# Kernel optimization log

Measured on AMD Instinct MI355X. Metric: run time of the kernel, lower is better.

Reference implementation:

```python
import jax, jax.numpy as jnp
from jax import lax

D_MODEL = 1024
BATCH = 8
SEQ = 2048
DEPTH = 2
DEC_BATCH = 32
DEC_SEQ = 64
PAST_LEN = 2048

CHUNK = 64
N_MIXERS = 2
N_GLA_LAYERS = (DEPTH + 1) // 2
N_FOX_LAYERS = DEPTH // 2

GLA_HEADS = 4
GLA_DK = D_MODEL // 2 // GLA_HEADS
GLA_DV = D_MODEL // GLA_HEADS
GLA_HK = GLA_HEADS * GLA_DK
GLA_HV = GLA_HEADS * GLA_DV
GLA_GATE_RANK = 16
GLA_GATE_TAU = 16.0
GLA_IN = 2 * GLA_HK + 2 * GLA_HV + GLA_GATE_RANK

FOX_HEADS = 16
FOX_HD = D_MODEL // FOX_HEADS
FOX_HW = FOX_HEADS * FOX_HD
FOX_IN = 3 * FOX_HW + FOX_HEADS
FOX_QBLOCK = 128
FOX_FORGET_BIAS_INIT = 3.0

D_FF = -(-8 * D_MODEL // (3 * 256)) * 256
EPS = 1e-6
MASK_VALUE = -1e30


def rmsnorm(x, g):
    xf = x.astype(jnp.float32)
    y = xf * lax.rsqrt(jnp.mean(xf * xf, axis=-1, keepdims=True) + EPS)
    return (y * g.astype(jnp.float32)).astype(x.dtype)


def swiglu(h, w_in, w_down):
    gu = h @ w_in
    gate, up = jnp.split(gu, [D_FF], axis=-1)
    return (jax.nn.silu(gate) * up) @ w_down


def gla_recurrence(q, k, v, g, s0):
    B, T = q.shape[:2]
    n = -(-T // CHUNK)
    pad = n * CHUNK - T

    def pad_t(a):
        return jnp.pad(a, ((0, 0), (0, pad), (0, 0), (0, 0)))

    def to_blocks(a):
        return a.reshape(B, n, CHUNK, a.shape[2], a.shape[3]).transpose(1, 0, 3, 2, 4)

    qc = to_blocks(pad_t(q)).astype(jnp.float32)
    kc = to_blocks(pad_t(k)).astype(jnp.float32)
    vc = to_blocks(pad_t(v)).astype(jnp.float32)
    gc = to_blocks(pad_t(g)).astype(jnp.float32)
    b = jnp.cumsum(gc, axis=3)
    b_last = b[:, :, :, -1:, :]
    qe = qc * jnp.exp(b) * (GLA_DK ** -0.5)
    ke = kc * jnp.exp(-b)
    kd = kc * jnp.exp(b_last - b)
    causal = jnp.tril(jnp.ones((CHUNK, CHUNK), dtype=bool))
    a = jnp.where(causal, jnp.einsum('nbhtd,nbhsd->nbhts', qe, ke), 0.0)
    o_intra = jnp.einsum('nbhts,nbhsv->nbhtv', a, vc)

    def step(s, xs):
        qe_c, kd_c, v_c, dec_c = xs
        o = jnp.einsum('bhtd,bhdv->bhtv', qe_c, s)
        s = s * dec_c[..., None] + jnp.einsum('bhsd,bhsv->bhdv', kd_c, v_c)
        return s, o

    s_fin, o_inter = lax.scan(step, s0.astype(jnp.float32),
                              (qe, kd, vc, jnp.exp(b_last[:, :, :, 0, :])))
    o = (o_intra + o_inter).transpose(1, 0, 3, 2, 4).reshape(B, n * CHUNK, GLA_HEADS, GLA_DV)[:, :T]
    return o.astype(q.dtype), s_fin.astype(s0.dtype)


def gla_mixer(h, s0, w_in, w_g2, b_g, norm_g, w_out):
    B, T, _ = h.shape
    proj = h @ w_in
    q, k, v, r, gl = jnp.split(proj, [GLA_HK, 2 * GLA_HK, 2 * GLA_HK + GLA_HV, 2 * GLA_HK + 2 * GLA_HV], axis=-1)
    q = q.reshape(B, T, GLA_HEADS, GLA_DK)
    k = k.reshape(B, T, GLA_HEADS, GLA_DK)
    v = v.reshape(B, T, GLA_HEADS, GLA_DV)
    g = (jax.nn.log_sigmoid((gl @ w_g2 + b_g).astype(jnp.float32)) / GLA_GATE_TAU)
    g = g.reshape(B, T, GLA_HEADS, GLA_DK)
    o, s = gla_recurrence(q, k, v, g, s0)
    o = rmsnorm(o, norm_g.reshape(GLA_HEADS, GLA_DV)).reshape(B, T, GLA_HV)
    return (o * jax.nn.silu(r)) @ w_out, s


def fox_attend(q, k, v, c_q, c_k, q_pos, k_pos):
    s = jnp.einsum('bqhd,bkhd->bhqk', q, k).astype(jnp.float32) * (FOX_HD ** -0.5)
    bias = c_q.transpose(0, 2, 1)[:, :, :, None] - c_k.transpose(0, 2, 1)[:, :, None, :]
    mask = k_pos[None, :] <= q_pos[:, None]
    p = jax.nn.softmax(jnp.where(mask, s + bias, MASK_VALUE), axis=-1)
    return jnp.einsum('bhqk,bkhd->bqhd', p.astype(v.dtype), v)


def fox_project(h, w_in, b_f):
    B, T, _ = h.shape
    proj = h @ w_in
    q, k, v, fl = jnp.split(proj, [FOX_HW, 2 * FOX_HW, 3 * FOX_HW], axis=-1)
    q = q.reshape(B, T, FOX_HEADS, FOX_HD)
    k = k.reshape(B, T, FOX_HEADS, FOX_HD)
    v = v.reshape(B, T, FOX_HEADS, FOX_HD)
    logf = jax.nn.log_sigmoid((fl + b_f).astype(jnp.float32))
    return q, k, v, logf


def fox_mixer_prompt(h, w_in, b_f, w_out):
    B, T, _ = h.shape
    q, k, v, logf = fox_project(h, w_in, b_f)
    c = jnp.cumsum(logf, axis=1)
    nb = T // FOX_QBLOCK
    qb = q.reshape(B, nb, FOX_QBLOCK, FOX_HEADS, FOX_HD).transpose(1, 0, 2, 3, 4)
    cb = c.reshape(B, nb, FOX_QBLOCK, FOX_HEADS).transpose(1, 0, 2, 3)
    pos = jnp.arange(T, dtype=jnp.int32)
    pb = pos.reshape(nb, FOX_QBLOCK)
    o = lax.map(lambda xs: fox_attend(xs[0], k, v, xs[1], c, xs[2], pos), (qb, cb, pb))
    o = o.transpose(1, 0, 2, 3, 4).reshape(B, T, FOX_HW)
    return o @ w_out, k, v, logf.astype(h.dtype)


def fox_mixer_sample(h, k_cache, v_cache, logf_cache, w_in, b_f, w_out):
    B, S, _ = h.shape
    P = k_cache.shape[1]
    q, k, v, logf = fox_project(h, w_in, b_f)
    k_all = jnp.concatenate([k_cache.astype(k.dtype), k], axis=1)
    v_all = jnp.concatenate([v_cache.astype(v.dtype), v], axis=1)
    c = jnp.cumsum(jnp.concatenate([logf_cache.astype(jnp.float32), logf], axis=1), axis=1)
    k_pos = jnp.arange(P + S, dtype=jnp.int32)
    q_pos = P + jnp.arange(S, dtype=jnp.int32)
    o = fox_attend(q, k_all, v_all, c[:, P:], c, q_pos, k_pos).reshape(B, S, FOX_HW)
    return o @ w_out, k, v, logf.astype(h.dtype)


def setup_inputs(seed: int = 0) -> dict:
    key = jax.random.key(seed)
    ks = jax.random.split(key, 24)
    nrm = lambda k, shape, scale: jax.random.normal(k, shape, jnp.float32) * scale
    return {
        "x_prompt": nrm(ks[0], (BATCH, SEQ, D_MODEL), 1.0),
        "x_sample": nrm(ks[1], (DEC_BATCH, DEC_SEQ, D_MODEL), 1.0),
        "state_gla": nrm(ks[2], (N_GLA_LAYERS, DEC_BATCH, GLA_HEADS, GLA_DK, GLA_DV), 0.5),
        "cache_fox_k": nrm(ks[3], (N_FOX_LAYERS, DEC_BATCH, PAST_LEN, FOX_HEADS, FOX_HD), 1.0),
        "cache_fox_v": nrm(ks[4], (N_FOX_LAYERS, DEC_BATCH, PAST_LEN, FOX_HEADS, FOX_HD), 1.0),
        "cache_fox_logf": jax.nn.log_sigmoid(FOX_FORGET_BIAS_INIT + nrm(ks[5], (N_FOX_LAYERS, DEC_BATCH, PAST_LEN, FOX_HEADS), 1.0)),
        "norm_mix": 1.0 + nrm(ks[6], (DEPTH, D_MODEL), 0.02),
        "gla_w_in": nrm(ks[7], (N_GLA_LAYERS, D_MODEL, GLA_IN), D_MODEL ** -0.5),
        "gla_w_g2": nrm(ks[8], (N_GLA_LAYERS, GLA_GATE_RANK, GLA_HK), GLA_GATE_RANK ** -0.5),
        "gla_b_g": nrm(ks[9], (N_GLA_LAYERS, GLA_HK), 0.1),
        "gla_norm": 1.0 + nrm(ks[10], (N_GLA_LAYERS, GLA_HV), 0.02),
        "gla_w_out": nrm(ks[11], (N_GLA_LAYERS, GLA_HV, D_MODEL), GLA_HV ** -0.5),
        "fox_w_in": nrm(ks[12], (N_FOX_LAYERS, D_MODEL, FOX_IN), D_MODEL ** -0.5),
        "fox_b_f": FOX_FORGET_BIAS_INIT + nrm(ks[13], (N_FOX_LAYERS, FOX_HEADS), 0.1),
        "fox_w_out": nrm(ks[14], (N_FOX_LAYERS, FOX_HW, D_MODEL), FOX_HW ** -0.5),
        "norm_ffn": 1.0 + nrm(ks[15], (DEPTH, D_MODEL), 0.02),
        "ffn_w_in": nrm(ks[16], (DEPTH, D_MODEL, 2 * D_FF), D_MODEL ** -0.5),
        "ffn_w_down": nrm(ks[17], (DEPTH, D_FF, D_MODEL), D_FF ** -0.5),
        "norm_final": 1.0 + nrm(ks[18], (D_MODEL,), 0.02),
    }


def reference(x_prompt, x_sample, state_gla, cache_fox_k, cache_fox_v, cache_fox_logf,
              norm_mix, gla_w_in, gla_w_g2, gla_b_g, gla_norm, gla_w_out,
              fox_w_in, fox_b_f, fox_w_out, norm_ffn, ffn_w_in, ffn_w_down, norm_final):
    xp, xs = x_prompt, x_sample
    gla_sp, gla_ss = [], []
    fox_kp, fox_vp, fox_fp, fox_ks, fox_vs, fox_fs = [], [], [], [], [], []
    for i in range(DEPTH):
        j = i // N_MIXERS
        hp = rmsnorm(xp, norm_mix[i])
        hs = rmsnorm(xs, norm_mix[i])
        if i % N_MIXERS == 0:
            s0 = jnp.zeros((xp.shape[0], GLA_HEADS, GLA_DK, GLA_DV), xp.dtype)
            op, sp = gla_mixer(hp, s0, gla_w_in[j], gla_w_g2[j], gla_b_g[j], gla_norm[j], gla_w_out[j])
            os_, ss = gla_mixer(hs, state_gla[j], gla_w_in[j], gla_w_g2[j], gla_b_g[j], gla_norm[j], gla_w_out[j])
            gla_sp.append(sp)
            gla_ss.append(ss)
        else:
            op, kp, vp, fp = fox_mixer_prompt(hp, fox_w_in[j], fox_b_f[j], fox_w_out[j])
            os_, ks_, vs_, fs_ = fox_mixer_sample(hs, cache_fox_k[j], cache_fox_v[j], cache_fox_logf[j],
                                                 fox_w_in[j], fox_b_f[j], fox_w_out[j])
            fox_kp.append(kp); fox_vp.append(vp); fox_fp.append(fp)
            fox_ks.append(ks_); fox_vs.append(vs_); fox_fs.append(fs_)
        xp = xp + op
        xs = xs + os_
        xp = xp + swiglu(rmsnorm(xp, norm_ffn[i]), ffn_w_in[i], ffn_w_down[i])
        xs = xs + swiglu(rmsnorm(xs, norm_ffn[i]), ffn_w_in[i], ffn_w_down[i])
    y_prompt = rmsnorm(xp, norm_final)
    y_sample = rmsnorm(xs, norm_final)
    gla_state_p = jnp.stack(gla_sp, axis=0)
    gla_state_s = jnp.stack(gla_ss, axis=0)
    fox_k_p = jnp.stack(fox_kp, axis=0)
    fox_v_p = jnp.stack(fox_vp, axis=0)
    fox_logf_p = jnp.stack(fox_fp, axis=0)
    fox_k_s = jnp.stack(fox_ks, axis=0)
    fox_v_s = jnp.stack(fox_vs, axis=0)
    fox_logf_s = jnp.stack(fox_fs, axis=0)
    return (y_prompt, y_sample, gla_state_p, fox_k_p, fox_v_p, fox_logf_p,
            gla_state_s, fox_k_s, fox_v_s, fox_logf_s)
```

## Files before the change

kernel.hip:

```cpp
#include <hip/hip_runtime.h>
#include <hip/hip_cooperative_groups.h>
#include <cstdio>
#include <cstdint>
#include <cmath>
namespace cg = cooperative_groups;
#define MK_MULTI 0
namespace pg8 {
#define PG8_LAS __attribute__((address_space(3)))
typedef unsigned short bf16_t;
typedef short bf16x8 __attribute__((ext_vector_type(8)));
typedef float f32x4 __attribute__((ext_vector_type(4)));
typedef unsigned u32x4 __attribute__((ext_vector_type(4)));
constexpr int BM = 256, BK = 64, HALF = 128, HTB = HALF * BK * 2  , STAGE_BYTES = 8 * HTB, NXCD = 8, WGM = 8;

__host__ __device__ __forceinline__ int lds_byte(int r, int c) { const int st = (r >> 4) * 2 + (c >> 5), rr = r & 15, cc = c & 31, ob = rr * 64 + cc * 2; return st * 1024 + (ob ^ (((ob >> 9) & 1) << 5)); }
__host__ __device__ __forceinline__ void stage_rc(int b, int& R, int& C) { const int st = b / 1024, sb = b % 1024, swz = sb ^ (((sb >> 9) & 1) << 5); R = (st >> 1) * 16 + swz / 64; C = (st & 1) * 32 + (swz % 64) / 2; }
__host__ __device__ __forceinline__ int perm32(int rho) { const int n = rho >> 4, i = rho & 15; return 8 * (i >> 2) + 4 * n + (i & 3); }

struct Unit { int pm, pn; };
struct Gemm { const bf16_t* A; const bf16_t* Bt; int M, N, K; };

struct StaticOrder {
    int nM, nN, nwg, G, c;
    __host__ __device__ void init(int M, int N, int G_, int c_) { nM = M / BM; nN = N / BM; nwg = nM * nN; G = G_; c = c_; }
// ... 164 lines not shown
__device__ __forceinline__ float bf2f(unsigned u) { return __uint_as_float(u << 16); }
__device__ __forceinline__ unsigned f2bf(float f) { unsigned u = __float_as_uint(f); return (u + 0x7fffu + ((u >> 16) & 1u)) >> 16; }
__device__ __forceinline__ unsigned pk(float lo, float hi) { return pg8::cvt_pk_bf16(lo, hi); }
__device__ __forceinline__ float wave_sum(float v) {
#pragma unroll
    for (int o = 1; o < 64; o <<= 1) v += __shfl_xor(v, o);
    return v;
}
__device__ __forceinline__ float log_sigmoid(float z) { return fminf(z, 0.f) - __logf(1.f + __expf(-fabsf(z))); }
__device__ __forceinline__ int crow(int r, int hi) { return (r & 3) + 8 * (r >> 2) + 4 * hi; }
__device__ __forceinline__ float dot4(f32x4 v) { return (v[0] * v[0] + v[1] * v[1]) + (v[2] * v[2] + v[3] * v[3]); }
#define MFMA32(a, b, c) __builtin_amdgcn_mfma_f32_32x32x16_bf16((a), (b), (c), 0, 0, 0)

#define XB_TMO      128
#define XB_XCNT(j)  (256  + 64 * (j))
#define XB_XSUB(j)  (1280 + 64 * (j))
#define XB_XGEN(j)  (2304 + 64 * (j))
#define XB_TOP      3328
#define XB_TOPGEN   3392
#define XCD_BAR_WORDS 3456
#define XB_SPIN_CAP (1u << 18)

__device__ __forceinline__ unsigned xb_ld(unsigned* p)              { return __hip_atomic_load(p, __ATOMIC_RELAXED, __HIP_MEMORY_SCOPE_AGENT); }
__device__ __forceinline__ unsigned xb_add(unsigned* p, unsigned v) { return __hip_atomic_fetch_add(p, v, __ATOMIC_RELAXED, __HIP_MEMORY_SCOPE_AGENT); }
__device__ __forceinline__ unsigned xb_xcc_id() { return (unsigned)__builtin_amdgcn_s_getreg((3 << 11) | 20) & 0xFu; }
#define XB_SPIN(cond, bar) do { unsigned _sp = 0; while (cond) { __builtin_amdgcn_s_sleep(1); \
    if ((++_sp & 255u) == 0u) { if (xb_ld(&(bar)[XB_TMO])) break; if (_sp > XB_SPIN_CAP) { atomicAdd(&(bar)[XB_TMO], 1u); break; } } } } while (0)

struct XcdBarrier {
    unsigned* bar; unsigned x;
    volatile LAS unsigned* st;
};

__device__ __forceinline__ XcdBarrier xcd_barrier_post(unsigned* bar, volatile LAS unsigned* st) {
    XcdBarrier b; b.bar = bar; b.x = xb_xcc_id(); b.st = st;
    if (threadIdx.x == 0) (void)xb_add(&bar[XB_XCNT(b.x)], 1u);
    return b;
}
__device__ __forceinline__ void xcd_barrier_complete(unsigned* bar, unsigned x, unsigned& nloc, unsigned& nx) {
    const unsigned G = gridDim.x * gridDim.y * gridDim.z;
    unsigned sum, cnt, mine, sp = 0u;
    for (;;) {
        sum = 0u; cnt = 0u; mine = 0u;
#pragma unroll
        for (unsigned j = 0; j < 16; ++j) { const unsigned c = xb_ld(&bar[XB_XCNT(j)]); sum += c; cnt += (c > 0u) ? 1u : 0u; mine = (j == x) ? c : mine; }
        if (sum == G) break;
        __builtin_amdgcn_s_sleep(1);
        if ((++sp & 255u) == 0u) { if (xb_ld(&bar[XB_TMO])) break; if (sp > XB_SPIN_CAP) { atomicAdd(&bar[XB_TMO], 1u); break; } }
    }
    nloc = mine > 0u ? mine : 1u; nx = cnt > 0u ? cnt : 1u;
}

__device__ __forceinline__ void xcd_barrier(const XcdBarrier& b) {
    asm volatile("s_waitcnt vmcnt(0)" ::: "memory");
    __syncthreads();
    if (threadIdx.x == 0) {
        unsigned* bar = b.bar;
        __builtin_amdgcn_s_waitcnt(0);
        unsigned nloc = b.st[0], nx = b.st[1];
        if (nloc == 0u) { xcd_barrier_complete(bar, b.x, nloc, nx); b.st[0] = nloc; b.st[1] = nx; }
        const unsigned old = xb_add(&bar[XB_XSUB(b.x)], 1u);
        const unsigned gen = old / nloc;
        if (old + 1u == (gen + 1u) * nloc) {
            __builtin_amdgcn_fence(__ATOMIC_RELEASE, "agent");
            asm volatile("s_waitcnt vmcnt(0)" ::: "memory");
            const unsigned og = xb_add(&bar[XB_TOP], 1u);
            const unsigned tg = og / nx;
            if (og + 1u == (tg + 1u) * nx) xb_add(&bar[XB_TOPGEN], 1u);
            else XB_SPIN(xb_ld(&bar[XB_TOPGEN]) == tg, bar);
            __builtin_amdgcn_fence(__ATOMIC_ACQUIRE, "agent");
            xb_add(&bar[XB_XGEN(b.x)], 1u);
            asm volatile("s_waitcnt vmcnt(0)" ::: "memory");
        } else {
            XB_SPIN(xb_ld(&bar[XB_XGEN(b.x)]) == gen, bar);
            __builtin_amdgcn_fence(__ATOMIC_ACQUIRE, "agent");
            asm volatile("s_waitcnt vmcnt(0)" ::: "memory");
        }
    }
    __syncthreads();
}

__device__ __forceinline__ void tr_item(const float* __restrict__ W, int K, int N, int nsrc0, bf16_t* WT, int drow0, const float* __restrict__ gain, LAS float* scr, int k0, int lane) {
    const int n = nsrc0 + (lane & 31);
#pragma unroll 8
    for (int i = 0; i < 32; ++i) {
        const int kk = 2 * i + (lane >> 5);
        float v = (n < N) ? W[(size_t)(k0 + kk) * N + n] : 0.f;
        if (gain) v *= gain[k0 + kk];
        scr[kk * 33 + (lane & 31)] = v;
    }
    asm volatile("s_waitcnt lgkmcnt(0)" ::: "memory");
    const int c = lane & 7;
#pragma unroll
    for (int j = 0; j < 4; ++j) {
        const int nn = (lane >> 3) + 8 * j; const LAS float* s = scr + (8 * c) * 33 + nn;
        u32x4 o; o.x = pk(s[0 * 33], s[1 * 33]); o.y = pk(s[2 * 33], s[3 * 33]); o.z = pk(s[4 * 33], s[5 * 33]); o.w = pk(s[6 * 33], s[7 * 33]);
        *(u32x4*)(WT + (size_t)(drow0 + nn) * K + k0 + 8 * c) = o;
    }
    asm volatile("s_waitcnt lgkmcnt(0)" ::: "memory");
}

__device__ __forceinline__ void p0_prologue(const Args& a, LAS unsigned char* lds, int vcu, int G) {
    const int tid = threadIdx.x, lane = tid & 63, wave = tid >> 6;
    LAS float* scr = (LAS float*)(lds + wave * 16384);
    const int gw = vcu * 8 + wave, NGW = G * 8;
    unsigned char* ws = a.ws;
    constexpr int I_IN = 16 * 104, I_OUT = 16 * 32, I_FI = 16 * 176, I_FD = 44 * 32;
    constexpr int NITEMS = 2 * I_IN + 2 * I_OUT + 2 * I_FI + 2 * I_FD;
    for (int it = gw; it < NITEMS; it += NGW) {
        int r = it;
        if (r < I_IN) { const int kb = r / 104, nb = r % 104; tr_item(a.in[I_GWIN], 1024, 3088, 32 * nb, (bf16_t*)(ws + WS_WGIN), 32 * nb, a.in[I_NMIX], scr, 64 * kb, lane); continue; } r -= I_IN;
        if (r < I_IN) { const int kb = r / 104, nb = r % 104; tr_item(a.in[I_FWIN], 1024, 3088, 32 * nb, (bf16_t*)(ws + WS_WFIN), 32 * nb, a.in[I_NMIX] + 1024, scr, 64 * kb, lane); continue; } r -= I_IN;
        if (r < I_OUT) { const int kb = r / 32, nb = r % 32; tr_item(a.in[I_GWOUT], 1024, 1024, 32 * nb, (bf16_t*)(ws + WS_WGOUT), 32 * nb, nullptr, scr, 64 * kb, lane); continue; } r -= I_OUT;
        if (r < I_OUT) { const int kb = r / 32, nb = r % 32; tr_item(a.in[I_FWOUT], 1024, 1024, 32 * nb, (bf16_t*)(ws + WS_WFOUT), 32 * nb, nullptr, scr, 64 * kb, lane); continue; } r -= I_OUT;
        if (r < 2 * I_FI) { const int li = r / I_FI; r -= li * I_FI; const int kb = r / 176, nb = r % 176, ns = 32 * nb, bj = ns / DFF, j = ns % DFF, drow = 256 * (j / 128) + 128 * bj + (j % 128);
            tr_item(a.in[I_FFIN] + (size_t)li * 1024 * 5632, 1024, 5632, ns, (bf16_t*)(ws + WS_WFFI + (size_t)li * 11 * MiB), drow, a.in[I_NFFN] + li * 1024, scr, 64 * kb, lane); continue; } r -= 2 * I_FI;
        { const int li = r / I_FD; r -= li * I_FD; const int kb = r / 32, nb = r % 32;
            tr_item(a.in[I_FFDN] + (size_t)li * DFF * 1024, DFF, 1024, 32 * nb, (bf16_t*)(ws + WS_WFFD + (size_t)li * 6 * MiB), 32 * nb, nullptr, scr, 64 * kb, lane); }
    }
    float* ss0 = (float*)(ws + WS_SS);
    bf16_t* XB = (bf16_t*)(ws + WS_XB);
    for (int m = gw; m < MT; m += NGW) {
        const float* xr = (m < MP) ? a.in[I_XP] + (size_t)m * DM : a.in[I_XS] + (size_t)(m - MP) * DM;
        f32x4 v[4]; float s = 0.f;
#pragma unroll
        for (int j = 0; j < 4; ++j) { v[j] = ((const f32x4*)xr)[lane + 64 * j]; s += dot4(v[j]); }
        s = wave_sum(s);
        if (lane == 0) ss0[m] = s;
#pragma unroll
        for (int j = 0; j < 4; ++j) { u32x2 o; o.x = pk(v[j][0], v[j][1]); o.y = pk(v[j][2], v[j][3]); ((u32x2*)(XB + (size_t)m * DM))[lane + 64 * j] = o; }
    }
}

__device__ __forceinline__ void p_final(const Args& a, int vcu, int G) {
    const int tid = threadIdx.x, lane = tid & 63, wave = tid >> 6;
    const int gw = vcu * 8 + wave, NGW = G * 8;
    const float* ss = (const float*)(a.ws + WS_SS + 4 * 131072);
    const float* XR = (const float*)(a.ws + WS_XR);
    const float* g = a.in[I_NFIN];
    f32x4 gv[4];
#pragma unroll
    for (int j = 0; j < 4; ++j) gv[j] = ((const f32x4*)g)[lane + 64 * j];
    for (int m = gw; m < MT; m += NGW) {
        const float rs = rsqrtf(ss[m] * (1.f / DM) + EPS);
#pragma unroll
        for (int j = 0; j < 4; ++j) { f32x4 v = ((const f32x4*)(XR + (size_t)m * DM))[lane + 64 * j]; ((f32x4*)(a.out + O_Y + (size_t)m * DM))[lane + 64 * j] = v * rs * gv[j]; }
    }
}

struct EpiGlaProj {
    static constexpr bool PERM = true, AFTER_DRAIN = false;
    const float* ss; bf16_t* proj; float* gl;
    __device__ __forceinline__ void operator()(const pg8::f32x4 (&acc)[2][2][4][2], const pg8::Unit& u, int wr, int wc, int fr, int fq) const {
        const int row0 = u.pm * 256 + wr * 64 + fr;
#pragma unroll
        for (int ai = 0; ai < 2; ++ai)
#pragma unroll
            for (int m = 0; m < 4; ++m) {
                const int row = row0 + ai * 128 + m * 16; const float rs = rsqrtf(ss[row] * (1.f / DM) + EPS);
                if (u.pn < 12) {
#pragma unroll
                    for (int bj = 0; bj < 2; ++bj) { const f32x4 v0 = acc[ai][bj][m][0] * rs, v1 = acc[ai][bj][m][1] * rs;
                        u32x4 w; w.x = pk(v0[0], v0[1]); w.y = pk(v0[2], v0[3]); w.z = pk(v1[0], v1[1]); w.w = pk(v1[2], v1[3]);
                        *(u32x4*)(proj + (size_t)row * NPJ + u.pn * 256 + bj * 128 + wc * 32 + 8 * fq) = w; }
                } else if (wc == 0 && fq < 2) {
#pragma unroll
                    for (int n = 0; n < 2; ++n) *(f32x4*)(gl + (size_t)row * 16 + 8 * fq + 4 * n) = acc[ai][0][m][n] * rs;
                }
            }
    }
};
struct EpiResid {
    static constexpr bool PERM = true, AFTER_DRAIN = false;
    const float* xin_p; const float* xin_s; float* xout; bf16_t* xb; float* ssout;
    __device__ __forceinline__ void operator()(const pg8::f32x4 (&acc)[2][2][4][2], const pg8::Unit& u, int wr, int wc, int fr, int fq) const {
        const int row0 = u.pm * 256 + wr * 64 + fr;
#pragma unroll
        for (int ai = 0; ai < 2; ++ai)
#pragma unroll
            for (int m = 0; m < 4; ++m) {
                const int row = row0 + ai * 128 + m * 16;
                const float* xi = (row < MP) ? xin_p + (size_t)row * DM : xin_s + (size_t)(row - MP) * DM;
                float sq = 0.f;
#pragma unroll
                for (int bj = 0; bj < 2; ++bj) { const int col = u.pn * 256 + bj * 128 + wc * 32 + 8 * fq;
                    const f32x4 a0 = *(const f32x4*)(xi + col) + acc[ai][bj][m][0], a1 = *(const f32x4*)(xi + col + 4) + acc[ai][bj][m][1];
                    *(f32x4*)(xout + (size_t)row * DM + col) = a0; *(f32x4*)(xout + (size_t)row * DM + col + 4) = a1;
                    u32x4 w; w.x = pk(a0[0], a0[1]); w.y = pk(a0[2], a0[3]); w.z = pk(a1[0], a1[1]); w.w = pk(a1[2], a1[3]);
                    *(u32x4*)(xb + (size_t)row * DM + col) = w;
                    sq += dot4(a0) + dot4(a1); }
                sq += __shfl_xor(sq, 16); sq += __shfl_xor(sq, 32);
                if (fq == 0) atomicAdd(ssout + row, sq);
            }
    }
};
struct EpiSwiglu {
    static constexpr bool PERM = true, AFTER_DRAIN = false;
    const float* ss; bf16_t* act;
    __device__ __forceinline__ void operator()(const pg8::f32x4 (&acc)[2][2][4][2], const pg8::Unit& u, int wr, int wc, int fr, int fq) const {
        const int row0 = u.pm * 256 + wr * 64 + fr;
#pragma unroll
        for (int ai = 0; ai < 2; ++ai)
#pragma unroll
            for (int m = 0; m < 4; ++m) {
                const int row = row0 + ai * 128 + m * 16; const float rs = rsqrtf(ss[row] * (1.f / DM) + EPS);
                float y[8];
#pragma unroll
                for (int n = 0; n < 2; ++n)
#pragma unroll
                    for (int i = 0; i < 4; ++i) { const float g = acc[ai][0][m][n][i] * rs, up = acc[ai][1][m][n][i] * rs; y[4 * n + i] = g * up * __builtin_amdgcn_rcpf(1.f + __expf(-g)); }
                u32x4 w; w.x = pk(y[0], y[1]); w.y = pk(y[2], y[3]); w.z = pk(y[4], y[5]); w.w = pk(y[6], y[7]);
                *(u32x4*)(act + (size_t)row * DFF + u.pn * 128 + wc * 32 + 8 * fq) = w;
            }
    }
};
struct EpiFoxProj {
    static constexpr bool PERM = true, AFTER_DRAIN = false;
    const float* ss; bf16_t* qkv; float* out; const float* bf;
    __device__ __forceinline__ void operator()(const pg8::f32x4 (&acc)[2][2][4][2], const pg8::Unit& u, int wr, int wc, int fr, int fq) const {
        const int row0 = u.pm * 256 + wr * 64 + fr;
        const int sect = u.pn >> 2;
#pragma unroll
        for (int ai = 0; ai < 2; ++ai)
#pragma unroll
            for (int m = 0; m < 4; ++m) {
                const int row = row0 + ai * 128 + m * 16; const float rs = rsqrtf(ss[row] * (1.f / DM) + EPS);
                if (u.pn < 12) {
                    const float sc = (sect == 0) ? rs * QSCALE2 : rs;
                    float* fdst = nullptr;
                    if (sect == 1) fdst = (row < MP) ? out + O_FKP + (size_t)row * DM : out + O_FKS + (size_t)(row - MP) * DM;
                    if (sect == 2) fdst = (row < MP) ? out + O_FVP + (size_t)row * DM : out + O_FVS + (size_t)(row - MP) * DM;
#pragma unroll
                    for (int bj = 0; bj < 2; ++bj) { const f32x4 v0 = acc[ai][bj][m][0] * sc, v1 = acc[ai][bj][m][1] * sc;
                        u32x4 w; w.x = pk(v0[0], v0[1]); w.y = pk(v0[2], v0[3]); w.z = pk(v1[0], v1[1]); w.w = pk(v1[2], v1[3]);
                        const int cl = bj * 128 + wc * 32 + 8 * fq;
                        *(u32x4*)(qkv + (size_t)row * NPJ + u.pn * 256 + cl) = w;
                        if (sect > 0) { float* d = fdst + (u.pn & 3) * 256 + cl; *(f32x4*)d = v0; *(f32x4*)(d + 4) = v1; } }
                } else if (wc == 0 && fq < 2) {
                    float* d = (row < MP) ? out + O_FLP + (size_t)row * 16 : out + O_FLS + (size_t)(row - MP) * 16;
#pragma unroll
                    for (int n = 0; n < 2; ++n) { const f32x4 v = acc[ai][0][m][n] * rs; f32x4 o;
#pragma unroll
                        for (int i = 0; i < 4; ++i) o[i] = log_sigmoid(v[i] + bf[8 * fq + 4 * n + i]);
                        *(f32x4*)(d + 8 * fq + 4 * n) = o; }
                }
            }
    }
};

constexpr int GL_OFF = 0, GSUM_OFF = 4096, DECS_OFF = 6144, QE_OFF = 8192, KE_OFF = 25600, VT_OFF = 43008, AL_OFF = 79872, KDT_OFF = 8192, OL_OFF = 8192;
constexpr int QES = 136, VTS = 72, OLS = 260;

template <int MODE> __device__ __forceinline__ void gla_item(const Args& a, LAS unsigned char* lds, int cid, int h) {
    const int tid = threadIdx.x, lane = tid & 63, w = tid >> 6, l31 = lane & 31, hi = lane >> 5;
    const int row0 = cid * 64;
    const bool prompt = cid < 256;
    LAS float* GLs = (LAS float*)(lds + GL_OFF); LAS float* GSUM = (LAS float*)(lds + GSUM_OFF); LAS float* DECS = (LAS float*)(lds + DECS_OFF);
    LAS bf16_t* QE = (LAS bf16_t*)(lds + QE_OFF); LAS bf16_t* KE = (LAS bf16_t*)(lds + KE_OFF); LAS bf16_t* VT = (LAS bf16_t*)(lds + VT_OFF);
    LAS bf16_t* AL = (LAS bf16_t*)(lds + AL_OFF); LAS bf16_t* KDT = (LAS bf16_t*)(lds + KDT_OFF);
    const bf16_t* P = (const bf16_t*)(a.ws + WS_PROJ) + (size_t)row0 * NPJ;
    const float* GL = (const float*)(a.ws + WS_GL);
    const float* state = a.in[I_STATE];

    bf16x8 sfr[8];
    if (MODE == 1) {
        if (prompt) {
            const bf16_t* sp = (const bf16_t*)(a.ws + WS_SPREV) + ((size_t)(cid * 4 + h) * 256 + 32 * w + l31) * 128 + 8 * hi;
#pragma unroll
            for (int ks = 0; ks < 8; ++ks) sfr[ks] = *(const bf16x8*)(sp + 16 * ks);
        } else {
            const float* s0 = state + ((size_t)((cid - 256) * 4 + h) * 128) * 256 + 32 * w + l31;
#pragma unroll
            for (int ks = 0; ks < 8; ++ks) { float f[8];
#pragma unroll
                for (int j = 0; j < 8; ++j) f[j] = s0[(size_t)(16 * ks + 8 * hi + j) * 256];
                u32x4 o; o.x = pk(f[0], f[1]); o.y = pk(f[2], f[3]); o.z = pk(f[4], f[5]); o.w = pk(f[6], f[7]); sfr[ks] = __builtin_bit_cast(bf16x8, o); }
        }
    }
    if (tid < 256) ((LAS f32x4*)GLs)[tid] = *(const f32x4*)(GL + (size_t)(row0 + (tid >> 2)) * 16 + (tid & 3) * 4);
    {
        const int dvv = tid & 255, th = tid >> 8; const bf16_t* vp = P + (size_t)(32 * th) * NPJ + 1024 + h * 256 + dvv;
#pragma unroll
        for (int q4 = 0; q4 < 4; ++q4) { unsigned e[8];
#pragma unroll
            for (int i = 0; i < 8; ++i) e[i] = vp[(size_t)(8 * q4 + i) * NPJ];
            u32x4 o; o.x = e[0] | (e[1] << 16); o.y = e[2] | (e[3] << 16); o.z = e[4] | (e[5] << 16); o.w = e[6] | (e[7] << 16);
            *(LAS u32x4*)(VT + dvv * VTS + 32 * th + 8 * q4) = o; }
    }
    __syncthreads();
    const int dk = tid & 127, tg = tid >> 7;
    float bc[16];
    {
        float wv[16];
#pragma unroll
        for (int j = 0; j < 16; ++j) wv[j] = a.in[I_GWG2][j * 512 + h * 128 + dk];
        const float bias = a.in[I_GBG][h * 128 + dk];
        float run = 0.f;
#pragma unroll
        for (int i = 0; i < 16; ++i) { const LAS f32x4* gp = (const LAS f32x4*)(GLs + (16 * tg + i) * 16); float z = bias;
#pragma unroll
            for (int j4 = 0; j4 < 4; ++j4) { const f32x4 gq = gp[j4]; z += gq[0] * wv[4 * j4] + gq[1] * wv[4 * j4 + 1] + gq[2] * wv[4 * j4 + 2] + gq[3] * wv[4 * j4 + 3]; }
            run += log_sigmoid(z) * (1.f / 16.f); bc[i] = run; }
        GSUM[tg * 128 + dk] = run;
    }
    __syncthreads();
    float off = 0.f, blast = 0.f;
#pragma unroll
    for (int g = 0; g < 4; ++g) { const float s = GSUM[g * 128 + dk]; blast += s; if (g < tg) off += s; }
    const bf16_t* kp = P + (size_t)(16 * tg) * NPJ + 512 + h * 128 + dk;
    if (MODE == 0) {
        float kd[16];
#pragma unroll
        for (int i = 0; i < 16; ++i) { const float b = bc[i] + off; kd[i] = bf2f(kp[(size_t)i * NPJ]) * __expf(blast - b); }
        u32x4 o0, o1; o0.x = pk(kd[0], kd[1]); o0.y = pk(kd[2], kd[3]); o0.z = pk(kd[4], kd[5]); o0.w = pk(kd[6], kd[7]);
        o1.x = pk(kd[8], kd[9]); o1.y = pk(kd[10], kd[11]); o1.z = pk(kd[12], kd[13]); o1.w = pk(kd[14], kd[15]);
        *(LAS u32x4*)(KDT + dk * VTS + 16 * tg) = o0; *(LAS u32x4*)(KDT + dk * VTS + 16 * tg + 8) = o1;
        if (tg == 0) { const float d = __expf(blast); DECS[dk] = d; if (prompt) ((float*)(a.ws + WS_DEC))[(size_t)(cid * 4 + h) * 128 + dk] = d; }
    } else {
        const bf16_t* qp = P + (size_t)(16 * tg) * NPJ + h * 128 + dk;
#pragma unroll
        for (int i = 0; i < 16; ++i) { const float b = bc[i] + off; const int t = 16 * tg + i;
            const float qe = bf2f(qp[(size_t)i * NPJ]) * __expf(b) * 0.08838834764831845f, ke = bf2f(kp[(size_t)i * NPJ]) * __expf(-b);
            QE[t * QES + dk] = (bf16_t)f2bf(qe); KE[t * QES + dk] = (bf16_t)f2bf(ke); }
    }
    __syncthreads();
    if (MODE == 0) {
        bf16x8 vf[4];
#pragma unroll
        for (int ks = 0; ks < 4; ++ks) vf[ks] = *(const LAS bf16x8*)(VT + (32 * w + l31) * VTS + 16 * ks + 8 * hi);
        f32x16 acc[4];
#pragma unroll
        for (int d = 0; d < 4; ++d) acc[d] = f32x16{};
#pragma unroll
        for (int d = 0; d < 4; ++d)
#pragma unroll
            for (int ks = 0; ks < 4; ++ks) { const bf16x8 kf = *(const LAS bf16x8*)(KDT + (32 * d + l31) * VTS + 16 * ks + 8 * hi);
                acc[d] = prompt ? MFMA32(vf[ks], kf, acc[d]) : MFMA32(kf, vf[ks], acc[d]); }
        if (prompt) {
            float* dst = (float*)(a.ws + WS_DST) + ((size_t)(cid * 4 + h) * 256 + 32 * w) * 128;
#pragma unroll
            for (int d = 0; d < 4; ++d)
#pragma unroll
                for (int r = 0; r < 16; ++r) dst[(size_t)crow(r, hi) * 128 + 32 * d + l31] = acc[d][r];
        } else {
            const size_t base = ((size_t)((cid - 256) * 4 + h) * 128) * 256;
            float* outs = a.out + O_GSS;
#pragma unroll
            for (int d = 0; d < 4; ++d)
#pragma unroll
                for (int r = 0; r < 16; ++r) { const int dkk = 32 * d + crow(r, hi); const size_t idx = base + (size_t)dkk * 256 + 32 * w + l31; outs[idx] = state[idx] * DECS[dkk] + acc[d][r]; }
        }
    } else {
        f32x16 o[2]; o[0] = f32x16{}; o[1] = f32x16{};
#pragma unroll
        for (int tb = 0; tb < 2; ++tb)
#pragma unroll
            for (int ks = 0; ks < 8; ++ks) { const bf16x8 qa = *(const LAS bf16x8*)(QE + (32 * tb + l31) * QES + 16 * ks + 8 * hi); o[tb] = MFMA32(qa, sfr[ks], o[tb]); }
        if (w < 3) {
            const int tb = (w > 0) ? 1 : 0, sb = (w == 2) ? 1 : 0;
            f32x16 am = f32x16{};
#pragma unroll
            for (int ks = 0; ks < 8; ++ks) { const bf16x8 qa = *(const LAS bf16x8*)(QE + (32 * tb + l31) * QES + 16 * ks + 8 * hi), kb = *(const LAS bf16x8*)(KE + (32 * sb + l31) * QES + 16 * ks + 8 * hi);
                am = MFMA32(qa, kb, am); }
#pragma unroll
            for (int r = 0; r < 16; ++r) { const int tl = crow(r, hi); float v = am[r]; if (tb == sb && l31 > tl) v = 0.f; AL[(32 * tb + tl) * VTS + 32 * sb + l31] = (bf16_t)f2bf(v); }
        }
        __syncthreads();
#pragma unroll
        for (int tb = 0; tb < 2; ++tb)
#pragma unroll
            for (int ks = 0; ks < 4; ++ks) { if (tb == 0 && ks >= 2) continue;
                const bf16x8 aa = *(const LAS bf16x8*)(AL + (32 * tb + l31) * VTS + 16 * ks + 8 * hi), vb = *(const LAS bf16x8*)(VT + (32 * w + l31) * VTS + 16 * ks + 8 * hi);
                o[tb] = MFMA32(aa, vb, o[tb]); }
        __syncthreads();
        LAS float* OL = (LAS float*)(lds + OL_OFF);
#pragma unroll
        for (int tb = 0; tb < 2; ++tb)
#pragma unroll
            for (int r = 0; r < 16; ++r) OL[(32 * tb + crow(r, hi)) * OLS + 32 * w + l31] = o[tb][r];
        __syncthreads();
        const f32x4 ng = *(const f32x4*)(a.in[I_GNORM] + h * 256 + 4 * lane);
        bf16_t* OG = (bf16_t*)(a.ws + WS_OG);
#pragma unroll
        for (int i = 0; i < 8; ++i) { const int t = 8 * w + i; const f32x4 v = *(const LAS f32x4*)(OL + t * OLS + 4 * lane);
            const float rs = rsqrtf(wave_sum(dot4(v)) * (1.f / 256.f) + EPS);
            const u32x2 rr = *(const u32x2*)(P + (size_t)t * NPJ + 2048 + h * 256 + 4 * lane);
            float rv[4] = {bf2f(rr.x & 0xffffu), bf2f(rr.x >> 16), bf2f(rr.y & 0xffffu), bf2f(rr.y >> 16)}; float y[4];
#pragma unroll
            for (int j = 0; j < 4; ++j) y[j] = v[j] * rs * ng[j] * rv[j] * __builtin_amdgcn_rcpf(1.f + __expf(-rv[j]));
            u32x2 ov; ov.x = pk(y[0], y[1]); ov.y = pk(y[2], y[3]);
            *(u32x2*)(OG + (size_t)(row0 + t) * DM + h * 256 + 4 * lane) = ov; }
    }
    __syncthreads();
}

__device__ __forceinline__ void gla_scan(const Args& a, int vcu, int G) {
    const int gt = vcu * 512 + threadIdx.x, NT_ = G * 512;
    const float* DST = (const float*)(a.ws + WS_DST); const float* DEC = (const float*)(a.ws + WS_DEC); bf16_t* SP = (bf16_t*)(a.ws + WS_SPREV);
    for (int it = gt; it < 32 * 8192; it += NT_) {
        const int bh = it >> 13, e4 = it & 8191, dv = e4 >> 5, dk4 = (e4 & 31) * 4, b = bh >> 2, h = bh & 3;
        f32x4 S = (f32x4){0.f, 0.f, 0.f, 0.f};
#pragma unroll 8
        for (int c = 0; c < 32; ++c) {
            const size_t ch = (size_t)((b * 32 + c) * 4 + h); const size_t base = (ch * 256 + dv) * 128 + dk4;
            const f32x4 ds = *(const f32x4*)(DST + base), de = *(const f32x4*)(DEC + ch * 128 + dk4);
            u32x2 o; o.x = pk(S[0], S[1]); o.y = pk(S[2], S[3]); *(u32x2*)(SP + base) = o;
            S = S * de + ds;
        }
        float* og = a.out + O_GSP + ((size_t)bh * 128 + dk4) * 256 + dv;
#pragma unroll
        for (int i = 0; i < 4; ++i) og[(size_t)i * 256] = S[i];
    }
}

__device__ __forceinline__ void fox_cumsum(const Args& a, LAS unsigned char* lds, int vcu, int G) {
    const int tid = threadIdx.x, hh = tid & 15, seg = tid >> 4;
    LAS float* SEG = (LAS float*)lds;
    for (int it = vcu; it < 40; it += G) {
        const bool prompt = it < 8; const int b = prompt ? it : it - 8; const int L = prompt ? 64 : 66, LT = prompt ? 2048 : 2112;
        const float* src0 = prompt ? a.out + O_FLP + (size_t)b * 2048 * 16 : a.in[I_CLF] + (size_t)b * 2048 * 16;
        const float* src1 = a.out + O_FLS + (size_t)b * 64 * 16;
        float* dst = (float*)(a.ws + (prompt ? WS_CP : WS_CS)) + (size_t)(b * 16 + hh) * LT;
        float s = 0.f;
        for (int i = 0; i < L; ++i) { const int t = seg * L + i; s += (t < 2048) ? src0[(size_t)t * 16 + hh] : src1[(size_t)(t - 2048) * 16 + hh]; }
        SEG[seg * 16 + hh] = s;
        __syncthreads();
        float run = 0.f;
        for (int g = 0; g < seg; ++g) run += SEG[g * 16 + hh];
        for (int i = 0; i < L; ++i) { const int t = seg * L + i; run += (t < 2048) ? src0[(size_t)t * 16 + hh] : src1[(size_t)(t - 2048) * 16 + hh]; dst[t] = run; }
        __syncthreads();
    }
}

constexpr int AT_KS = 72, AT_VS = 68, AT_BUF = 18432, AT_VOFF = 9216, AT_COFF = 17920;
struct TileRegs { u32x4 k0, k1, v0, v1; float ck; };

template <bool SAMPLE> __device__ __forceinline__ void attn_load(TileRegs& R, const Args& a, int b, int h, int t, const float* cbase, int tid) {
    const int kvl = tid >> 3, ch = tid & 7, kp = tid >> 4, c4 = tid & 15;
    if (SAMPLE && t < 32) {
        const float* kptr = a.in[I_CK] + (((size_t)b * 2048 + 64 * t + kvl) * 16 + h) * 64 + 8 * ch;
        R.k0 = *(const u32x4*)kptr; R.k1 = *(const u32x4*)(kptr + 4);
        const float* vptr = a.in[I_CV] + (((size_t)b * 2048 + 64 * t + 2 * kp) * 16 + h) * 64 + 4 * c4;
        R.v0 = *(const u32x4*)vptr; R.v1 = *(const u32x4*)(vptr + 1024);
    } else {
        const size_t rowbase = SAMPLE ? (size_t)(MP + b * 64) : (size_t)(b * 2048 + 64 * t);
        const bf16_t* qkv = (const bf16_t*)(a.ws + WS_PROJ);
        R.k0 = *(const u32x4*)(qkv + (rowbase + kvl) * NPJ + 1024 + h * 64 + 8 * ch);
        const bf16_t* vptr = qkv + (rowbase + 2 * kp) * NPJ + 2048 + h * 64 + 4 * c4;
        const u32x2 x0 = *(const u32x2*)vptr, x1 = *(const u32x2*)(vptr + NPJ);
        R.v0.x = x0.x; R.v0.y = x0.y; R.v1.x = x1.x; R.v1.y = x1.y;
    }
    if (tid < 64) R.ck = cbase[64 * t + tid] * LOG2E;
}
__device__ __forceinline__ void attn_store(const TileRegs& R, LAS unsigned char* buf, bool f32src, int tid) {
    const int kvl = tid >> 3, ch = tid & 7, kp = tid >> 4, c4 = tid & 15;
    LAS unsigned* VT32 = (LAS unsigned*)(buf + AT_VOFF);
    if (f32src) {
        u32x4 o; o.x = pk(__uint_as_float(R.k0.x), __uint_as_float(R.k0.y)); o.y = pk(__uint_as_float(R.k0.z), __uint_as_float(R.k0.w));
        o.z = pk(__uint_as_float(R.k1.x), __uint_as_float(R.k1.y)); o.w = pk(__uint_as_float(R.k1.z), __uint_as_float(R.k1.w));
        *(LAS u32x4*)(buf + (kvl * AT_KS + 8 * ch) * 2) = o;
#pragma unroll
        for (int i = 0; i < 4; ++i) VT32[(4 * c4 + i) * (AT_VS / 2) + kp] = pk(__uint_as_float(R.v0[i]), __uint_as_float(R.v1[i]));
    } else {
        *(LAS u32x4*)(buf + (kvl * AT_KS + 8 * ch) * 2) = R.k0;
        VT32[(4 * c4 + 0) * (AT_VS / 2) + kp] = (R.v0.x & 0xffffu) | (R.v1.x << 16);
        VT32[(4 * c4 + 1) * (AT_VS / 2) + kp] = (R.v0.x >> 16) | (R.v1.x & 0xffff0000u);
        VT32[(4 * c4 + 2) * (AT_VS / 2) + kp] = (R.v0.y & 0xffffu) | (R.v1.y << 16);
        VT32[(4 * c4 + 3) * (AT_VS / 2) + kp] = (R.v0.y >> 16) | (R.v1.y & 0xffff0000u);
    }
    if (tid < 64) { const float c = -R.ck; const unsigned h1 = f2bf(c); const float r1 = c - bf2f(h1); const unsigned h2 = f2bf(r1); const unsigned h3 = f2bf(r1 - bf2f(h2));
        u32x2 o; o.x = h1 | (h2 << 16); o.y = h3; ((LAS u32x2*)(buf + AT_COFF))[tid] = o; }
}

template <bool QLDS> __device__ __forceinline__ void attn_tile(const LAS unsigned char* buf, const bf16x8 (&qf)[4], const LAS bf16x8* qlds, float cq2, int qpos, int kv0, bool diag, float& mrun, float& lrun, f32x16 (&ot)[2], int l31, int hi) {
    const LAS bf16_t* Ks = (const LAS bf16_t*)buf; const LAS bf16_t* VTs = (const LAS bf16_t*)(buf + AT_VOFF); const LAS u32x2* CKs = (const LAS u32x2*)(buf + AT_COFF);
    f32x16 p0, p1;
#pragma unroll
    for (int r = 0; r < 16; ++r) { p0[r] = cq2; p1[r] = cq2; }
    {
        const u32x2 b0 = CKs[l31], b1 = CKs[32 + l31];
        const unsigned msk = hi ? 0u : 0xffffffffu;
        u32x4 x0; x0.x = b0.x & msk; x0.y = b0.y & msk; x0.z = 0u; x0.w = 0u;
        u32x4 x1; x1.x = b1.x & msk; x1.y = b1.y & msk; x1.z = 0u; x1.w = 0u;
        u32x4 qx; qx.x = 0x3F803F80u & msk; qx.y = 0x00003F80u & msk; qx.z = 0u; qx.w = 0u;
        p0 = MFMA32(__builtin_bit_cast(bf16x8, x0), __builtin_bit_cast(bf16x8, qx), p0); p1 = MFMA32(__builtin_bit_cast(bf16x8, x1), __builtin_bit_cast(bf16x8, qx), p1);
    }
#pragma unroll
    for (int ks = 0; ks < 4; ++ks) { const bf16x8 k0 = *(const LAS bf16x8*)(Ks + l31 * AT_KS + 16 * ks + 8 * hi), k1 = *(const LAS bf16x8*)(Ks + (32 + l31) * AT_KS + 16 * ks + 8 * hi);
        const bf16x8 qq = QLDS ? qlds[ks * 64] : qf[ks];
        p0 = MFMA32(k0, qq, p0); p1 = MFMA32(k1, qq, p1); }
    __builtin_amdgcn_sched_barrier(0);
    if (diag) {
        int qp = qpos - kv0; asm volatile("" : "+v"(qp));
#pragma unroll
        for (int r = 0; r < 16; ++r) { const int kv = crow(r, hi); if (kv > qp) p0[r] = -INFINITY; if (kv + 32 > qp) p1[r] = -INFINITY; }
    }
    float rm = fmaxf(p0[0], p1[0]);
#pragma unroll
    for (int r = 1; r < 16; ++r) rm = fmaxf(rm, fmaxf(p0[r], p1[r]));
    rm = fmaxf(rm, __shfl_xor(rm, 32));
    if (__all(rm < mrun - 40.f)) return;
    const float mn = fmaxf(mrun, rm);
    if (__any(mn > mrun)) {
        const float alpha = __builtin_amdgcn_exp2f(mrun - mn);
        lrun *= alpha;
#pragma unroll
        for (int r = 0; r < 16; ++r) { ot[0][r] *= alpha; ot[1][r] *= alpha; }
        mrun = mn;
    }
    float rs = 0.f;
#pragma unroll
    for (int r = 0; r < 16; ++r) { p0[r] = __builtin_amdgcn_exp2f(p0[r] - mrun); p1[r] = __builtin_amdgcn_exp2f(p1[r] - mrun); rs += p0[r] + p1[r]; }
    lrun += rs;
// ... 214 lines not shown
```

Before: 1.978 ms.

## Batch global loads ahead of use in prologue, final norm, GLA and cumsum loops

Several latency-bound loops now issue their global loads in batches before using them: the weight transpose preloads all 32 column values, the input-norm and final-norm loops process three rows per iteration with all loads issued first, the GLA chunk kernel hoists k/q and gate-row reads ahead of LDS work, and the forget-gate cumsum loads fixed-size chunks into registers. The aim is more memory-level parallelism and less exposed load latency in these small phases. The cost is higher register pressure, which could lower occupancy in the GLA chunk kernel.

```diff
diff --git a/kernel.hip b/kernel.hip
--- a/kernel.hip
+++ b/kernel.hip
@@ -270,10 +270,14 @@
 
 __device__ __forceinline__ void tr_item(const float* __restrict__ W, int K, int N, int nsrc0, bf16_t* WT, int drow0, const float* __restrict__ gain, LAS float* scr, int k0, int lane) {
     const int n = nsrc0 + (lane & 31);
-#pragma unroll 8
+    float wv_[32];
+    const float* wp_ = W + (size_t)(k0 + (lane >> 5)) * N + ((n < N) ? n : 0);
+#pragma unroll
+    for (int i = 0; i < 32; ++i) wv_[i] = wp_[(size_t)(2 * i) * N];
+#pragma unroll
     for (int i = 0; i < 32; ++i) {
         const int kk = 2 * i + (lane >> 5);
-        float v = (n < N) ? W[(size_t)(k0 + kk) * N + n] : 0.f;
+        float v = (n < N) ? wv_[i] : 0.f;
         if (gain) v *= gain[k0 + kk];
         scr[kk * 33 + (lane & 31)] = v;
     }
@@ -308,15 +312,20 @@
     }
     float* ss0 = (float*)(ws + WS_SS);
     bf16_t* XB = (bf16_t*)(ws + WS_XB);
-    for (int m = gw; m < MT; m += NGW) {
-        const float* xr = (m < MP) ? a.in[I_XP] + (size_t)m * DM : a.in[I_XS] + (size_t)(m - MP) * DM;
-        f32x4 v[4]; float s = 0.f;
-#pragma unroll
-        for (int j = 0; j < 4; ++j) { v[j] = ((const f32x4*)xr)[lane + 64 * j]; s += dot4(v[j]); }
-        s = wave_sum(s);
-        if (lane == 0) ss0[m] = s;
-#pragma unroll
-        for (int j = 0; j < 4; ++j) { u32x2 o; o.x = pk(v[j][0], v[j][1]); o.y = pk(v[j][2], v[j][3]); ((u32x2*)(XB + (size_t)m * DM))[lane + 64 * j] = o; }
+    for (int m0 = gw; m0 < MT; m0 += 3 * NGW) {
+        f32x4 v[3][4];
+#pragma unroll
+        for (int q = 0; q < 3; ++q) { const int m = m0 + q * NGW; if (m < MT) { const float* xr = (m < MP) ? a.in[I_XP] + (size_t)m * DM : a.in[I_XS] + (size_t)(m - MP) * DM;
+#pragma unroll
+            for (int j = 0; j < 4; ++j) v[q][j] = ((const f32x4*)xr)[lane + 64 * j]; } }
+#pragma unroll
+        for (int q = 0; q < 3; ++q) { const int m = m0 + q * NGW; if (m < MT) { float s = 0.f;
+#pragma unroll
+            for (int j = 0; j < 4; ++j) s += dot4(v[q][j]);
+            s = wave_sum(s);
+            if (lane == 0) ss0[m] = s;
+#pragma unroll
+            for (int j = 0; j < 4; ++j) { u32x2 o; o.x = pk(v[q][j][0], v[q][j][1]); o.y = pk(v[q][j][2], v[q][j][3]); ((u32x2*)(XB + (size_t)m * DM))[lane + 64 * j] = o; } } }
     }
 }
 
@@ -329,10 +338,16 @@
     f32x4 gv[4];
 #pragma unroll
     for (int j = 0; j < 4; ++j) gv[j] = ((const f32x4*)g)[lane + 64 * j];
-    for (int m = gw; m < MT; m += NGW) {
-        const float rs = rsqrtf(ss[m] * (1.f / DM) + EPS);
-#pragma unroll
-        for (int j = 0; j < 4; ++j) { f32x4 v = ((const f32x4*)(XR + (size_t)m * DM))[lane + 64 * j]; ((f32x4*)(a.out + O_Y + (size_t)m * DM))[lane + 64 * j] = v * rs * gv[j]; }
+    for (int m0 = gw; m0 < MT; m0 += 3 * NGW) {
+        f32x4 v[3][4]; float rs[3];
+#pragma unroll
+        for (int q = 0; q < 3; ++q) { const int m = m0 + q * NGW; if (m < MT) { rs[q] = rsqrtf(ss[m] * (1.f / DM) + EPS);
+#pragma unroll
+            for (int j = 0; j < 4; ++j) v[q][j] = ((const f32x4*)(XR + (size_t)m * DM))[lane + 64 * j]; } }
+#pragma unroll
+        for (int q = 0; q < 3; ++q) { const int m = m0 + q * NGW; if (m < MT) {
+#pragma unroll
+            for (int j = 0; j < 4; ++j) ((f32x4*)(a.out + O_Y + (size_t)m * DM))[lane + 64 * j] = v[q][j] * rs[q] * gv[j]; } }
     }
 }
 
@@ -465,6 +480,16 @@
                 u32x4 o; o.x = pk(f[0], f[1]); o.y = pk(f[2], f[3]); o.z = pk(f[4], f[5]); o.w = pk(f[6], f[7]); sfr[ks] = __builtin_bit_cast(bf16x8, o); }
         }
     }
+    unsigned kraw[16], qraw[16];
+    {
+        const int dk_ = tid & 127, tg_ = tid >> 7;
+        const bf16_t* kp_ = P + (size_t)(16 * tg_) * NPJ + 512 + h * 128 + dk_;
+#pragma unroll
+        for (int i = 0; i < 16; ++i) kraw[i] = kp_[(size_t)i * NPJ];
+        if (MODE == 1) { const bf16_t* qp_ = P + (size_t)(16 * tg_) * NPJ + h * 128 + dk_;
+#pragma unroll
+            for (int i = 0; i < 16; ++i) qraw[i] = qp_[(size_t)i * NPJ]; }
+    }
     if (tid < 256) ((LAS f32x4*)GLs)[tid] = *(const f32x4*)(GL + (size_t)(row0 + (tid >> 2)) * 16 + (tid & 3) * 4);
     {
         const int dvv = tid & 255, th = tid >> 8; const bf16_t* vp = P + (size_t)(32 * th) * NPJ + 1024 + h * 256 + dvv;
@@ -495,20 +520,18 @@
     float off = 0.f, blast = 0.f;
 #pragma unroll
     for (int g = 0; g < 4; ++g) { const float s = GSUM[g * 128 + dk]; blast += s; if (g < tg) off += s; }
-    const bf16_t* kp = P + (size_t)(16 * tg) * NPJ + 512 + h * 128 + dk;
     if (MODE == 0) {
         float kd[16];
 #pragma unroll
-        for (int i = 0; i < 16; ++i) { const float b = bc[i] + off; kd[i] = bf2f(kp[(size_t)i * NPJ]) * __expf(blast - b); }
+        for (int i = 0; i < 16; ++i) { const float b = bc[i] + off; kd[i] = bf2f(kraw[i]) * __expf(blast - b); }
         u32x4 o0, o1; o0.x = pk(kd[0], kd[1]); o0.y = pk(kd[2], kd[3]); o0.z = pk(kd[4], kd[5]); o0.w = pk(kd[6], kd[7]);
         o1.x = pk(kd[8], kd[9]); o1.y = pk(kd[10], kd[11]); o1.z = pk(kd[12], kd[13]); o1.w = pk(kd[14], kd[15]);
         *(LAS u32x4*)(KDT + dk * VTS + 16 * tg) = o0; *(LAS u32x4*)(KDT + dk * VTS + 16 * tg + 8) = o1;
         if (tg == 0) { const float d = __expf(blast); DECS[dk] = d; if (prompt) ((float*)(a.ws + WS_DEC))[(size_t)(cid * 4 + h) * 128 + dk] = d; }
     } else {
-        const bf16_t* qp = P + (size_t)(16 * tg) * NPJ + h * 128 + dk;
 #pragma unroll
         for (int i = 0; i < 16; ++i) { const float b = bc[i] + off; const int t = 16 * tg + i;
-            const float qe = bf2f(qp[(size_t)i * NPJ]) * __expf(b) * 0.08838834764831845f, ke = bf2f(kp[(size_t)i * NPJ]) * __expf(-b);
+            const float qe = bf2f(qraw[i]) * __expf(b) * 0.08838834764831845f, ke = bf2f(kraw[i]) * __expf(-b);
             QE[t * QES + dk] = (bf16_t)f2bf(qe); KE[t * QES + dk] = (bf16_t)f2bf(ke); }
     }
     __syncthreads();
@@ -539,6 +562,9 @@
                 for (int r = 0; r < 16; ++r) { const int dkk = 32 * d + crow(r, hi); const size_t idx = base + (size_t)dkk * 256 + 32 * w + l31; outs[idx] = state[idx] * DECS[dkk] + acc[d][r]; }
         }
     } else {
+        u32x2 rraw[8];
+#pragma unroll
+        for (int i = 0; i < 8; ++i) rraw[i] = *(const u32x2*)(P + (size_t)(8 * w + i) * NPJ + 2048 + h * 256 + 4 * lane);
         f32x16 o[2]; o[0] = f32x16{}; o[1] = f32x16{};
 #pragma unroll
         for (int tb = 0; tb < 2; ++tb)
@@ -572,7 +598,7 @@
 #pragma unroll
         for (int i = 0; i < 8; ++i) { const int t = 8 * w + i; const f32x4 v = *(const LAS f32x4*)(OL + t * OLS + 4 * lane);
             const float rs = rsqrtf(wave_sum(dot4(v)) * (1.f / 256.f) + EPS);
-            const u32x2 rr = *(const u32x2*)(P + (size_t)t * NPJ + 2048 + h * 256 + 4 * lane);
+            const u32x2 rr = rraw[i];
             float rv[4] = {bf2f(rr.x & 0xffffu), bf2f(rr.x >> 16), bf2f(rr.y & 0xffffu), bf2f(rr.y >> 16)}; float y[4];
 #pragma unroll
             for (int j = 0; j < 4; ++j) y[j] = v[j] * rs * ng[j] * rv[j] * __builtin_amdgcn_rcpf(1.f + __expf(-rv[j]));
@@ -601,22 +627,35 @@
     }
 }
 
+template <int L, int C> __device__ __forceinline__ void cumsum_item(const float* src0, const float* src1, float* dst, LAS float* SEG, int hh, int seg) {
+    float s = 0.f;
+#pragma unroll 1
+    for (int c0 = 0; c0 < L; c0 += C) { float v[C];
+#pragma unroll
+        for (int i = 0; i < C; ++i) { const int t = seg * L + c0 + i; v[i] = (t < 2048) ? src0[(unsigned)(t * 16 + hh)] : src1[(unsigned)((t - 2048) * 16 + hh)]; }
+#pragma unroll
+        for (int i = 0; i < C; ++i) s += v[i]; }
+    SEG[seg * 16 + hh] = s;
+    __syncthreads();
+    float run = 0.f;
+    for (int g = 0; g < seg; ++g) run += SEG[g * 16 + hh];
+#pragma unroll 1
+    for (int c0 = 0; c0 < L; c0 += C) { float v[C];
+#pragma unroll
+        for (int i = 0; i < C; ++i) { const int t = seg * L + c0 + i; v[i] = (t < 2048) ? src0[(unsigned)(t * 16 + hh)] : src1[(unsigned)((t - 2048) * 16 + hh)]; }
+#pragma unroll
+        for (int i = 0; i < C; ++i) { run += v[i]; dst[seg * L + c0 + i] = run; } }
+    __syncthreads();
+}
 __device__ __forceinline__ void fox_cumsum(const Args& a, LAS unsigned char* lds, int vcu, int G) {
     const int tid = threadIdx.x, hh = tid & 15, seg = tid >> 4;
     LAS float* SEG = (LAS float*)lds;
     for (int it = vcu; it < 40; it += G) {
-        const bool prompt = it < 8; const int b = prompt ? it : it - 8; const int L = prompt ? 64 : 66, LT = prompt ? 2048 : 2112;
+        const bool prompt = it < 8; const int b = prompt ? it : it - 8;
         const float* src0 = prompt ? a.out + O_FLP + (size_t)b * 2048 * 16 : a.in[I_CLF] + (size_t)b * 2048 * 16;
         const float* src1 = a.out + O_FLS + (size_t)b * 64 * 16;
-        float* dst = (float*)(a.ws + (prompt ? WS_CP : WS_CS)) + (size_t)(b * 16 + hh) * LT;
-        float s = 0.f;
-        for (int i = 0; i < L; ++i) { const int t = seg * L + i; s += (t < 2048) ? src0[(size_t)t * 16 + hh] : src1[(size_t)(t - 2048) * 16 + hh]; }
-        SEG[seg * 16 + hh] = s;
-        __syncthreads();
-        float run = 0.f;
-        for (int g = 0; g < seg; ++g) run += SEG[g * 16 + hh];
-        for (int i = 0; i < L; ++i) { const int t = seg * L + i; run += (t < 2048) ? src0[(size_t)t * 16 + hh] : src1[(size_t)(t - 2048) * 16 + hh]; dst[t] = run; }
-        __syncthreads();
+        if (prompt) cumsum_item<64, 32>(src0, src1, (float*)(a.ws + WS_CP) + (size_t)(b * 16 + hh) * 2048, SEG, hh, seg);
+        else cumsum_item<66, 22>(src0, src1, (float*)(a.ws + WS_CS) + (size_t)(b * 16 + hh) * 2112, SEG, hh, seg);
     }
 }
 
```

Measured after the change: 1.820 ms. 1.09x faster.
